# Kernel optimization log

Hardware: AMD Instinct MI355X
Metric: run time of the kernel (lower is better)

Reference implementation:

```python
"""Hybrid bidirectional encoder trunk: DEPTH layers with parallel head groups (Hymba-style).

Each layer:
  h = RMSNorm(x)
  z = h @ W_in  (one combined projection; columns split among the MLA group and the SWA group)
  MLA group : multi-head latent attention (low-rank q and kv latents, decoupled rotary key), dense and
              bidirectional, evaluated over 128-query blocks
  SWA group : windowed grouped-query attention (|i-j| <= 128) over banded 128-blocks, learned per-head
              sink logit, shared T5 relative-position bias
  x = x + W_o @ concat(RMSNorm(mla_out), RMSNorm(swa_out))
  x = x + ConvGLU(RMSNorm(x))      (gated MLP with centred depthwise conv, width 3, on the gate branch)
  x = x + sigmoid(x W_pg + b_pg) * (p[i] W_pp)   (per-layer input embedding)
Final RMSNorm.

Inputs: x (BATCH, SEQ, D_MODEL) f32, p (DEPTH, BATCH, SEQ, 256) f32, positions (BATCH, SEQ) int32,
plus parameters. Output: (BATCH, SEQ, D_MODEL).
"""
import math
import jax, jax.numpy as jnp
from jax import lax
import numpy as np

D_MODEL = 2048
BATCH = 2
SEQ = 16384
DEPTH = 2

PLE_DIM = 256
EPS = 1e-6
BLOCK = 128
MLA_HEADS = 8
MLA_NOPE = 128
MLA_ROPE = 64
MLA_V = 128
Q_RANK = 384
KV_RANK = 256
ROPE_THETA = 10000.0
SWA_HEADS = 8
SWA_KV_HEADS = 2
SWA_GROUP = SWA_HEADS // SWA_KV_HEADS
HEAD_DIM = 128
WINDOW = 128
NUM_BUCKETS = 32
T5_MAX_DISTANCE = 128
D_FF = 5504
CONV_W = 3
MLA_WIDTH = MLA_HEADS * MLA_V
SWA_WIDTH = SWA_HEADS * HEAD_DIM
MIX_WIDTH = MLA_WIDTH + SWA_WIDTH
IN_SPLITS = (Q_RANK, KV_RANK, MLA_ROPE, SWA_HEADS * HEAD_DIM, SWA_KV_HEADS * HEAD_DIM, SWA_KV_HEADS * HEAD_DIM)
IN_WIDTH = sum(IN_SPLITS)
IN_OFFSETS = tuple(int(v) for v in np.cumsum(IN_SPLITS)[:-1])
NEG = -1e30


def rmsnorm(x, g):
    x32 = x.astype(jnp.float32)
    y = x32 * lax.rsqrt(jnp.mean(x32 * x32, axis=-1, keepdims=True) + EPS)
    return (y * g.astype(jnp.float32)).astype(x.dtype)


def rope_tables(positions):
    inv_freq = ROPE_THETA ** (-jnp.arange(0, MLA_ROPE, 2, dtype=jnp.float32) / MLA_ROPE)
    ang = positions.astype(jnp.float32)[..., None] * inv_freq
    return jnp.cos(ang), jnp.sin(ang)


def apply_rope(t, cos, sin):
    t32 = t.astype(jnp.float32)
    t1, t2 = t32[..., : MLA_ROPE // 2], t32[..., MLA_ROPE // 2:]
    return jnp.concatenate([t1 * cos - t2 * sin, t1 * sin + t2 * cos], axis=-1).astype(t.dtype)


def t5_bucket(rel):
    half = NUM_BUCKETS // 2
    max_exact = half // 2
    ret = jnp.where(rel > 0, half, 0)
    n = jnp.abs(rel)
    nf = jnp.maximum(n, max_exact).astype(jnp.float32)
    large = max_exact + (jnp.log(nf / max_exact) / math.log(T5_MAX_DISTANCE / max_exact)
                         * (half - max_exact)).astype(jnp.int32)
    large = jnp.minimum(large, half - 1)
    return ret + jnp.where(n < max_exact, n, large)


def mla_attention(z_cq, z_ckv, z_kr, cq_norm, ckv_norm, w_uq, w_ukv, cos, sin):
    B, S = z_cq.shape[:2]
    nb = S // BLOCK
    q = (rmsnorm(z_cq, cq_norm) @ w_uq).reshape(B, S, MLA_HEADS, MLA_NOPE + MLA_ROPE)
    q_nope = q[..., :MLA_NOPE]
    q_rope = apply_rope(q[..., MLA_NOPE:], cos[:, :, None], sin[:, :, None])
    kv = (rmsnorm(z_ckv, ckv_norm) @ w_ukv).reshape(B, S, MLA_HEADS, MLA_NOPE + MLA_V)
    k_nope, v = kv[..., :MLA_NOPE], kv[..., MLA_NOPE:]
    k_rope = apply_rope(z_kr, cos, sin)
    scale = 1.0 / math.sqrt(MLA_NOPE + MLA_ROPE)
    qn_b = jnp.moveaxis(q_nope.reshape(B, nb, BLOCK, MLA_HEADS, MLA_NOPE), 1, 0)
    qr_b = jnp.moveaxis(q_rope.reshape(B, nb, BLOCK, MLA_HEADS, MLA_ROPE), 1, 0)

    def one_block(args):
        qn, qr = args
        s = (jnp.einsum('bqhd,bkhd->bhqk', qn, k_nope)
             + jnp.einsum('bqhd,bkd->bhqk', qr, k_rope)).astype(jnp.float32) * scale
        pr = jax.nn.softmax(s, axis=-1).astype(v.dtype)
        return jnp.einsum('bhqk,bkhd->bqhd', pr, v)

    o = lax.map(one_block, (qn_b, qr_b))
    return jnp.moveaxis(o, 0, 1).reshape(B, S, MLA_WIDTH)


def _neighbours(t):
    pad = [(0, 0), (1, 1)] + [(0, 0)] * (t.ndim - 2)
    tp = jnp.pad(t, pad)
    return jnp.concatenate([tp[:, :-2], tp[:, 1:-1], tp[:, 2:]], axis=2)


def swa_attention(q, k, v, positions, sink, t5_bias):
    B, S = q.shape[:2]
    nb = S // BLOCK
    qb = q.reshape(B, nb, BLOCK, SWA_KV_HEADS, SWA_GROUP, HEAD_DIM)
    kn = _neighbours(k.reshape(B, nb, BLOCK, SWA_KV_HEADS, HEAD_DIM))
    vn = _neighbours(v.reshape(B, nb, BLOCK, SWA_KV_HEADS, HEAD_DIM))
    pq = positions.reshape(B, nb, BLOCK)
    pk = _neighbours(pq)
    kidx = (jnp.arange(nb)[:, None] - 1) * BLOCK + jnp.arange(3 * BLOCK)[None, :]
    valid = (kidx >= 0) & (kidx < S)
    rel = pk[:, :, None, :] - pq[:, :, :, None]
    mask = (jnp.abs(rel) <= WINDOW) & valid[None, :, None, :]
    bias = jnp.take(t5_bias.T, t5_bucket(rel), axis=1)
    bias = bias.reshape(SWA_KV_HEADS, SWA_GROUP, B, nb, BLOCK, 3 * BLOCK).transpose(2, 3, 0, 1, 4, 5)
    scale = 1.0 / math.sqrt(HEAD_DIM)
    s = jnp.einsum('bnqhgd,bnkhd->bnhgqk', qb, kn).astype(jnp.float32) * scale + bias.astype(jnp.float32)
    s = jnp.where(mask[:, :, None, None], s, NEG)
    sk = sink.astype(jnp.float32).reshape(SWA_KV_HEADS, SWA_GROUP)[None, None, :, :, None, None]
    m = jnp.maximum(jnp.max(s, axis=-1, keepdims=True), sk)
    e = jnp.exp(s - m)
    pr = e / (jnp.sum(e, axis=-1, keepdims=True) + jnp.exp(sk - m))
    o = jnp.einsum('bnhgqk,bnkhd->bnqhgd', pr.astype(v.dtype), vn)
    return o.reshape(B, S, SWA_WIDTH)


def depthwise_conv3(t, w, b):
    tp = jnp.pad(t, ((0, 0), (1, 1), (0, 0)))
    return tp[:, :-2] * w[0] + tp[:, 1:-1] * w[1] + tp[:, 2:] * w[2] + b


def setup_inputs(seed: int = 0) -> dict:
    key = jax.random.key(seed)
    ks = iter(jax.random.split(key, 32))
    f32 = jnp.float32

    def nrm(shape, fan_in):
        return jax.random.normal(next(ks), shape, f32) * (fan_in ** -0.5)

    def gain(shape):
        return 1.0 + 0.02 * jax.random.normal(next(ks), shape, f32)

    x = jax.random.normal(next(ks), (BATCH, SEQ, D_MODEL), f32)
    p = jax.random.normal(next(ks), (DEPTH, BATCH, SEQ, PLE_DIM), f32)
    offs = jax.random.randint(next(ks), (BATCH, 1), 0, 1024, dtype=jnp.int32)
    positions = (jnp.arange(SEQ, dtype=jnp.int32)[None, :] + offs).astype(jnp.int32)
    return {
        "x": x,
        "p": p,
        "positions": positions,
        "attn_norm": gain((DEPTH, D_MODEL)),
        "w_in": nrm((DEPTH, D_MODEL, IN_WIDTH), D_MODEL),
        "cq_norm": gain((DEPTH, Q_RANK)),
        "ckv_norm": gain((DEPTH, KV_RANK)),
        "w_uq": nrm((DEPTH, Q_RANK, MLA_HEADS * (MLA_NOPE + MLA_ROPE)), Q_RANK),
        "w_ukv": nrm((DEPTH, KV_RANK, MLA_HEADS * (MLA_NOPE + MLA_V)), KV_RANK),
        "swa_sink": 0.5 * jax.random.normal(next(ks), (DEPTH, SWA_HEADS), f32),
        "t5_bias": 0.5 * jax.random.normal(next(ks), (NUM_BUCKETS, SWA_HEADS), f32),
        "mla_out_norm": gain((DEPTH, MLA_WIDTH)),
        "swa_out_norm": gain((DEPTH, SWA_WIDTH)),
        "w_o": nrm((DEPTH, MIX_WIDTH, D_MODEL), MIX_WIDTH),
        "ffn_norm": gain((DEPTH, D_MODEL)),
        "w_gate": nrm((DEPTH, D_MODEL, D_FF), D_MODEL),
        "w_up": nrm((DEPTH, D_MODEL, D_FF), D_MODEL),
        "conv_w": nrm((DEPTH, CONV_W, D_FF), CONV_W),
        "conv_b": 0.01 * jax.random.normal(next(ks), (DEPTH, D_FF), f32),
        "w_down": nrm((DEPTH, D_FF, D_MODEL), D_FF),
        "ple_gate_w": nrm((DEPTH, D_MODEL, D_MODEL), D_MODEL),
        "ple_gate_b": 0.01 * jax.random.normal(next(ks), (DEPTH, D_MODEL), f32),
        "ple_proj": nrm((DEPTH, PLE_DIM, D_MODEL), PLE_DIM),
        "final_norm": gain((D_MODEL,)),
    }


def reference(x, p, positions, attn_norm, w_in, cq_norm, ckv_norm, w_uq, w_ukv, swa_sink, t5_bias,
              mla_out_norm, swa_out_norm, w_o, ffn_norm, w_gate, w_up, conv_w, conv_b, w_down,
              ple_gate_w, ple_gate_b, ple_proj, final_norm):
    B, S = x.shape[:2]
    cos, sin = rope_tables(positions)
    for i in range(DEPTH):
        h = rmsnorm(x, attn_norm[i])
        z = h @ w_in[i]
        z_cq, z_ckv, z_kr, z_q, z_k, z_v = jnp.split(z, IN_OFFSETS, axis=-1)
        mla_o = mla_attention(z_cq, z_ckv, z_kr, cq_norm[i], ckv_norm[i], w_uq[i], w_ukv[i], cos, sin)
        swa_o = swa_attention(z_q.reshape(B, S, SWA_HEADS, HEAD_DIM),
                              z_k.reshape(B, S, SWA_KV_HEADS, HEAD_DIM),
                              z_v.reshape(B, S, SWA_KV_HEADS, HEAD_DIM),
                              positions, swa_sink[i], t5_bias)
        mixed = jnp.concatenate([rmsnorm(mla_o, mla_out_norm[i]), rmsnorm(swa_o, swa_out_norm[i])], axis=-1)
        x = x + mixed @ w_o[i]
        h2 = rmsnorm(x, ffn_norm[i])
        g = depthwise_conv3(h2 @ w_gate[i], conv_w[i], conv_b[i])
        x = x + (jax.nn.silu(g) * (h2 @ w_up[i])) @ w_down[i]
        x = x + jax.nn.sigmoid(x @ ple_gate_w[i] + ple_gate_b[i]) * (p[i] @ ple_proj[i])
    return rmsnorm(x, final_norm)
```

## Files before the change

kernel.hip:

```cpp
#include <hip/hip_runtime.h>
#include <hip/hip_cooperative_groups.h>
#include <cstdio>
#include <cstdint>
namespace cg = cooperative_groups;

#ifndef MK_PHMASK
#define MK_PHMASK 0xFFFFFFFFu
#endif
#define EN(k) (((MK_PHMASK) >> (k)) & 1u)
#ifndef MK_DUP
#define MK_DUP -1
#endif
#ifndef MK_MULTI
#define MK_MULTI 0
#endif

constexpr int BATCH = 2, SEQ = 16384, T = BATCH * SEQ, DM = 2048, DEPTH = 2, PLE = 256;
constexpr int QRANK = 384, KVRANK = 256, ROPE = 64, NH = 8;
constexpr int INW = 2240, ZW = 2304;
constexpr int OFF_CQ = 0, OFF_CKV = 384, OFF_KR = 640, OFF_SQ = 704, OFF_SK = 1728, OFF_SV = 1984;
constexpr int QW = 1536, KVW = 2048, FF = 5504, GUW = 2 * FF;
constexpr float EPS = 1e-6f;
constexpr int NPH_LAYER = 12, NPHASE = DEPTH * NPH_LAYER + 1;

// ... 273 lines not shown
        E(acc, cur, wr, wc, fr, fq);
        if (!has_next) break;
        float zz1; asm volatile("v_mov_b32 %0, 0" : "=v"(zz1));
#pragma unroll
        for (int a = 0; a < 2; ++a)
#pragma unroll
            for (int b = 0; b < 2; ++b)
#pragma unroll
                for (int m = 0; m < 4; ++m)
#pragma unroll
                    for (int n = 0; n < 2; ++n) acc[a][b][m][n] = (f32x4){zz1, zz1, zz1, zz1};
        cur = nxt; cA = nA; cB = nB; ++ui;
        if constexpr (ALIGN_EPI) { if (wr == 1) PG8_BAR; }
    }
    PG8_WAIT_V(0);
    if constexpr (!ALIGN_EPI) { if (wr == 0) PG8_BAR; }
    PG8_BAR;
#undef PG8_SA
#undef PG8_SB
#undef PG8_STAGE
#undef PG8_LDA
#undef PG8_LDB
#undef PG8_MMA
#undef PG8_WAIT_V
#undef PG8_WAIT_L
#undef PG8_BAR
#undef PG8_SCHED
}
}

namespace att {
constexpr int QBLK = 32, KVBLK = 64;
constexpr int SHM_V = 16384, SHM_K = 16384, SHM_KR = 8192;
constexpr int OFF_K = 0, OFF_KRL = OFF_K + 3 * SHM_K, OFF_V = OFF_KRL + 3 * SHM_KR, OFF_WSF = OFF_V + 3 * SHM_V, OFF_BT = OFF_WSF + 8 * 64 * 4, LDS_END = OFF_BT + 768 * 4;
constexpr float THR = 8.f, LOG2E = 1.4426950408889634f;
constexpr float SC_MLA = 0.07216878364870322f  , SC_SWA = 0.08838834764831845f  ;
#define KSWZ(row, colB) ((row) * 256 + ((colB) ^ (((row) & 7) << 4)))
#define KRSWZ(row, colB) ((row) * 128 + ((colB) ^ (((row) & 7) << 4)))
#define SBAR() __builtin_amdgcn_sched_barrier(0)
__device__ __forceinline__ int crow(int r, int hi) { return (r & 3) + 8 * (r >> 2) + 4 * hi; }

template <bool MLA>
__device__ __forceinline__ void partialSM(f32x16& p0, f32x16& p1, float& m_reg, float& mn, float& alpha) {
    constexpr float SCL = MLA ? SC_MLA : 1.f, C = SCL * LOG2E;
    float pmax = p0[0];
#pragma unroll
    for (int r = 1; r < 16; ++r) pmax = fmaxf(pmax, p0[r]);
#pragma unroll
    for (int r = 0; r < 16; ++r) pmax = fmaxf(pmax, p1[r]);
    { auto rr = __builtin_amdgcn_permlane32_swap(__float_as_uint(pmax), __float_as_uint(pmax), false, false);
      pmax = fmaxf(__uint_as_float(rr[0]), __uint_as_float(rr[1])); }
    if (__builtin_expect(__all(pmax - m_reg <= THR / SCL), 1)) { mn = m_reg; alpha = 1.f; }
    else { mn = fmaxf(m_reg, pmax); alpha = __builtin_amdgcn_exp2f((m_reg - mn) * C); m_reg = mn; }
    const float mnC = -mn * C;
#pragma unroll
    for (int r = 0; r < 16; ++r) p0[r] = fmaf(p0[r], C, mnC);
#pragma unroll
    for (int r = 0; r < 16; ++r) p1[r] = fmaf(p1[r], C, mnC);
#pragma unroll
    for (int r = 0; r < 16; ++r) p0[r] = __builtin_amdgcn_exp2f(p0[r]);
}
template <bool FIRST>
__device__ __forceinline__ void partialSM_mla(f32x16& p0, f32x16& p1, float& m_reg, f32x16& negm, float& alpha) {
    constexpr float THRL = THR * LOG2E;
    float pmax = p0[0];
#pragma unroll
    for (int r = 1; r < 16; ++r) pmax = fmaxf(pmax, p0[r]);
// ... 82 lines not shown
        if (MLA && s_ == 8) { LFIN(); PK4(p1, 8, pa3); }
        SBAR();
    }
    if (!MLA) { LFIN(); PK4(p1, 8, pa3); }
}
#undef PK4
#undef LFIN
__device__ __forceinline__ int v_st(int k, int c) { const int kk = (k & ~0xC) | ((k & 4) << 1) | ((k & 8) >> 1); return ((kk >> 3) * 4 + (c >> 5)) * 512 + ((kk & 7) * 32 + (c & 31)) * 2; }
__device__ __forceinline__ int v_rd_base(int lane) { return ((lane & 3) << 3) | (((lane >> 2) & 3) << 6) | (((lane >> 4) & 1) << 5) | (((lane >> 5) & 1) << 8); }
constexpr int v_rd_off(int d0, int ks, int half) { return d0 * 512 + ks * 4096 + half * 2048; }
template <int OFF> __device__ __forceinline__ s16x4 tr_read(int vb) {
    s16x4 r; asm volatile("ds_read_b64_tr_b16 %0, %1 offset:%2" : "=&v"(r) : "v"(vb), "i"(OFF) : "memory"); return r;
}
template <int KS> __device__ __forceinline__ void pv_ks(f32x16* o, int vb, bf16x8 pa) {
    const s16x4 l0 = tr_read<v_rd_off(0, KS, 0)>(vb), h0 = tr_read<v_rd_off(0, KS, 1)>(vb), l1 = tr_read<v_rd_off(1, KS, 0)>(vb), h1 = tr_read<v_rd_off(1, KS, 1)>(vb);
    const s16x4 l2 = tr_read<v_rd_off(2, KS, 0)>(vb), h2 = tr_read<v_rd_off(2, KS, 1)>(vb), l3 = tr_read<v_rd_off(3, KS, 0)>(vb), h3 = tr_read<v_rd_off(3, KS, 1)>(vb);
    asm volatile("s_waitcnt lgkmcnt(0)" ::: "memory"); SBAR();
#define PK(L, H) (bf16x8){L[0], L[1], L[2], L[3], H[0], H[1], H[2], H[3]}
    o[0] = __builtin_amdgcn_mfma_f32_32x32x16_bf16(pa, PK(l0, h0), o[0], 0, 0, 0);
    o[1] = __builtin_amdgcn_mfma_f32_32x32x16_bf16(pa, PK(l1, h1), o[1], 0, 0, 0);
    o[2] = __builtin_amdgcn_mfma_f32_32x32x16_bf16(pa, PK(l2, h2), o[2], 0, 0, 0);
    o[3] = __builtin_amdgcn_mfma_f32_32x32x16_bf16(pa, PK(l3, h3), o[3], 0, 0, 0);
#undef PK
}
__device__ __forceinline__ void pv_d0(f32x16* o, int vb, bf16x8 pa0, bf16x8 pa1, bf16x8 pa2, bf16x8 pa3) {
    pv_ks<0>(o, vb, pa0); pv_ks<1>(o, vb, pa1); pv_ks<2>(o, vb, pa2); pv_ks<3>(o, vb, pa3);
}
__device__ __forceinline__ void swa_fix(f32x16& p0, f32x16& p1, const float* bt, int relb, int hi) {
    const float* bp = bt + (relb + 384 + 4 * hi);
#pragma unroll
    for (int r = 0; r < 16; ++r) { const int c = (r & 3) + 8 * (r >> 2); p0[r] = fmaf(p0[r], SC_SWA, bp[c]); p1[r] = fmaf(p1[r], SC_SWA, bp[c + 32]); }
}

template <bool MLA, int ldq, int ldk, int ldo>
__device__ __forceinline__ void attn_unit(const bf16_t* Qb, const bf16_t* Kh, const bf16_t* Vh, const bf16_t* Krh,
                                          bf16_t* Ob, const int NT, char* lds, const int rel0, const float sink, const int wave_s) {
    constexpr int NQ = MLA ? 12 : 8;
    int tid_ = tid_now(wave_s); asm volatile("" : "+v"(tid_));
    const int tid = tid_, wid = tid >> 6, lane = tid & 63, r32 = lane & 31, hi = lane >> 5;
    const int widu = __builtin_amdgcn_readfirstlane(wid);
    LAS unsigned char* ldsl = (LAS unsigned char*)lds;
    char* V_lds = lds + OFF_V; char* K_lds = lds + OFF_K; char* Kr_lds = lds + OFF_KRL;
    float* ws = (float*)(lds + OFF_WSF) + wid * 64; float* li_l = ws; float* al_l = ws + 32;
    const float* bt = (const float*)(lds + OFF_BT);
    float m_reg = MLA ? -1e30f : sink, l_reg = MLA ? 0.f : 1.f; f32x16 o[4] = {}; bf16x8 qr[NQ];
    const bf16_t* Qw = Qb + (long)(wid * QBLK + r32) * ldq + hi * 8;
#pragma unroll
    for (int d0 = 0; d0 < NQ; ++d0) qr[d0] = *(const GAS bf16x8*)(Qw + d0 * 16);
    int koff, voff, kroff;
    { const int b = wid * 1024 + lane * 16;
      { const int row = b >> 8, cB = (b & 255) ^ ((row & 7) << 4); koff = row * ldk + (cB >> 1); }
      { const int sub = b >> 9, kk = (sub >> 2) * 8 + ((b & 511) >> 6), c = (sub & 3) * 32 + ((b & 63) >> 1), k = (kk & ~0xC) | ((kk & 4) << 1) | ((kk & 8) >> 1); voff = k * ldk + c; }
      { const int row = b >> 7, cB = (b & 127) ^ ((row & 7) << 4); kroff = row * ROPE + (cB >> 1); } }
    const int vb0 = (int)(uintptr_t)V_lds + v_rd_base(lane);
    const int relq = rel0 - wid * QBLK - r32;
#define DMA_K(t, s) do { const bf16_t* kp_ = Kh + (long)(t) * KVBLK * ldk; \
    __builtin_amdgcn_global_load_lds((const unsigned*)(kp_ + koff), (LAS unsigned*)(ldsl + OFF_K + (s) * SHM_K + widu * 1024), 16, 0, 0); \
    __builtin_amdgcn_global_load_lds((const unsigned*)(kp_ + 32 * ldk + koff), (LAS unsigned*)(ldsl + OFF_K + (s) * SHM_K + 8192 + widu * 1024), 16, 0, 0); \
    if constexpr (MLA) __builtin_amdgcn_global_load_lds((const unsigned*)(Krh + (long)(t) * KVBLK * ROPE + kroff), (LAS unsigned*)(ldsl + OFF_KRL + (s) * SHM_KR + widu * 1024), 16, 0, 0); } while (0)
#define DMA_V(t, s) do { const bf16_t* vp_ = Vh + (long)(t) * KVBLK * ldk; \
    __builtin_amdgcn_global_load_lds((const unsigned*)(vp_ + voff), (LAS unsigned*)(ldsl + OFF_V + (s) * SHM_V + widu * 1024), 16, 0, 0); \
    __builtin_amdgcn_global_load_lds((const unsigned*)(vp_ + 32 * ldk + voff), (LAS unsigned*)(ldsl + OFF_V + (s) * SHM_V + 8192 + widu * 1024), 16, 0, 0); } while (0)
#define WAITBAR_FULL() asm volatile("s_waitcnt vmcnt(0) lgkmcnt(0)\n\ts_barrier" ::: "memory")
#define WAITBAR_G1() do { if constexpr (MLA) asm volatile("s_waitcnt vmcnt(5) lgkmcnt(0)\n\ts_barrier" ::: "memory"); else asm volatile("s_waitcnt vmcnt(4) lgkmcnt(0)\n\ts_barrier" ::: "memory"); } while (0)
#define WAITBAR_G2() do { if constexpr (MLA) asm volatile("s_waitcnt vmcnt(10) lgkmcnt(0)\n\ts_barrier" ::: "memory"); else asm volatile("s_waitcnt vmcnt(8) lgkmcnt(0)\n\ts_barrier" ::: "memory"); } while (0)
#define RESC(a) do { if (__any((a) < 1.f)) { if (hi == 0) al_l[r32] = (a); asm volatile("s_waitcnt lgkmcnt(0)" ::: "memory"); \
    _Pragma("unroll") for (int d = 0; d < 4; ++d) _Pragma("unroll") for (int r = 0; r < 16; ++r) o[d][r] *= al_l[crow(r, hi)]; } } while (0)
#define FIX(P0, P1, t) do { if constexpr (!MLA) swa_fix(P0, P1, bt, relq + (t) * KVBLK, hi); } while (0)
#define ROT() do { sp = sc; sc = sn; sn = (sn == 2) ? 0 : sn + 1; } while (0)
    f32x16 pA0, pA1, pB0, pB1; float mnA, mnB, alA, alB, ps0; bf16x8 pa0, pa1, pa2, pa3;
    f32x16 negm = f32x16{}; if constexpr (MLA) { m_reg = 0.f; asm volatile("" : "+v"(negm)); }
#define PSM(P0, P1, MN, AL, FIRST) do { if constexpr (MLA) partialSM_mla<FIRST>(P0, P1, m_reg, negm, AL); else partialSM<false>(P0, P1, m_reg, MN, AL); pack_p0(P0, pa0, pa1, ps0); } while (0)
    int sp = 2, sc = 0, sn = 1;
    DMA_K(0, 0); DMA_K(1, 1); DMA_V(0, 0); DMA_K(2, 2); DMA_V(1, 1);
    WAITBAR_G2();
    qkt<MLA>(pA0, pA1, K_lds, Kr_lds, qr, r32, hi, negm); FIX(pA0, pA1, 0); PSM(pA0, pA1, mnA, alA, true);
    WAITBAR_G1();
    DMA_K(3, 0); DMA_V(2, 2);
    ROT();
    for (int j = 1; j + 1 < NT; j += 2) {
        SBAR(); qkt_fin<MLA>(pB0, pB1, K_lds + sc * SHM_K, Kr_lds + sc * SHM_KR, qr, r32, hi, negm, pA1, alA, l_reg, ps0, pa2, pa3); FIX(pB0, pB1, j); SBAR();
        pv_d0(o, vb0 + sp * SHM_V, pa0, pa1, pa2, pa3); PSM(pB0, pB1, mnB, alB, false);
        RESC(alB);
        WAITBAR_G1();
        if (j + 3 < NT) DMA_K(j + 3, sc); DMA_V(j + 2, sp);
        ROT();
        SBAR(); qkt_fin<MLA>(pA0, pA1, K_lds + sc * SHM_K, Kr_lds + sc * SHM_KR, qr, r32, hi, negm, pB1, alB, l_reg, ps0, pa2, pa3); FIX(pA0, pA1, j + 1); SBAR();
        pv_d0(o, vb0 + sp * SHM_V, pa0, pa1, pa2, pa3); PSM(pA0, pA1, mnA, alA, false);
        RESC(alA);
        if (j + 3 < NT) { WAITBAR_G1(); } else { WAITBAR_FULL(); }
        if (j + 4 < NT) DMA_K(j + 4, sc); if (j + 3 < NT) DMA_V(j + 3, sp);
        ROT();
    }
    SBAR(); qkt_fin<MLA>(pB0, pB1, K_lds + sc * SHM_K, Kr_lds + sc * SHM_KR, qr, r32, hi, negm, pA1, alA, l_reg, ps0, pa2, pa3); FIX(pB0, pB1, NT - 1); SBAR();
    pv_d0(o, vb0 + sp * SHM_V, pa0, pa1, pa2, pa3); PSM(pB0, pB1, mnB, alB, false);
    RESC(alB);
    fin_p1(pB1, alB, l_reg, ps0, pa2, pa3); SBAR();
    pv_d0(o, vb0 + sc * SHM_V, pa0, pa1, pa2, pa3);
    if (hi == 0) li_l[r32] = l_reg; asm volatile("s_waitcnt lgkmcnt(0)" ::: "memory");
    float rli[16];
#pragma unroll
    for (int r = 0; r < 16; ++r) rli[r] = __builtin_amdgcn_rcpf(li_l[crow(r, hi)]);
    bf16_t* Ow = Ob + (long)(wid * QBLK) * ldo;
#pragma unroll
    for (int r = 0; r < 16; ++r) { const int orow = crow(r, hi);
#pragma unroll
        for (int d0 = 0; d0 < 4; ++d0) *(GAS bf16_t*)(Ow + (long)orow * ldo + d0 * 32 + r32) = (bf16_t)(cvt_pk_bf16(o[d0][r] * rli[r], 0.f) & 0xffffu); }
    WAITBAR_FULL();
#undef DMA_K
#undef DMA_V
#undef WAITBAR_FULL
#undef WAITBAR_G1
#undef WAITBAR_G2
#undef RESC
#undef FIX
#undef ROT
#undef PSM
}
}

#define XB_TMO      128
#define XB_XCNT(j)  (256  + 64 * (j))
#define XB_XSUB(j)  (1280 + 64 * (j))
#define XB_XGEN(j)  (2304 + 64 * (j))
#define XB_TOP      3328
#define XB_TOPGEN   3392
#define XCD_BAR_WORDS 3456
#define XB_SPIN_CAP (1u << 22)
__device__ __forceinline__ unsigned xb_ld(unsigned* p)              { return __hip_atomic_load(p, __ATOMIC_RELAXED, __HIP_MEMORY_SCOPE_AGENT); }
__device__ __forceinline__ unsigned xb_add(unsigned* p, unsigned v) { return __hip_atomic_fetch_add(p, v, __ATOMIC_RELAXED, __HIP_MEMORY_SCOPE_AGENT); }
__device__ __forceinline__ unsigned xb_xcc_id() { return (unsigned)__builtin_amdgcn_s_getreg((3 << 11) | 20) & 0xFu; }
#define XB_SPIN(cond, bar) do { unsigned _sp = 0; while (cond) { __builtin_amdgcn_s_sleep(1); \
    if ((++_sp & 255u) == 0u) { if (xb_ld(&(bar)[XB_TMO])) break; if (_sp > XB_SPIN_CAP) { atomicAdd(&(bar)[XB_TMO], 1u); break; } } } } while (0)
struct XcdBarrier { unsigned* bar; unsigned x; volatile LAS unsigned* st; };
__device__ __forceinline__ XcdBarrier xcd_barrier_post(unsigned* bar, volatile LAS unsigned* st, int wave_s) {
    XcdBarrier b; b.bar = bar; b.x = xb_xcc_id(); b.st = st;
// ... 13 lines not shown
    }
    nloc = mine > 0u ? mine : 1u; nx = cnt > 0u ? cnt : 1u;
}
__device__ __forceinline__ void xcd_barrier(const XcdBarrier& b, int wave_s) {
    asm volatile("s_waitcnt vmcnt(0)" ::: "memory");
    __syncthreads();
    if (tid_now(wave_s) == 0) {
        unsigned* bar = b.bar;
        __builtin_amdgcn_s_waitcnt(0);
        unsigned nloc = b.st[0], nx = b.st[1];
        if (nloc == 0u) { xcd_barrier_complete(bar, b.x, nloc, nx); b.st[0] = nloc; b.st[1] = nx; }
        const unsigned old = xb_add(&bar[XB_XSUB(b.x)], 1u);
        const unsigned gen = old / nloc;
        if (old + 1u == (gen + 1u) * nloc) {
            __builtin_amdgcn_fence(__ATOMIC_RELEASE, "agent");
            asm volatile("s_waitcnt vmcnt(0)" ::: "memory");
            const unsigned og = xb_add(&bar[XB_TOP], 1u);
            const unsigned tg = og / nx;
            if (og + 1u == (tg + 1u) * nx) xb_add(&bar[XB_TOPGEN], 1u);
            else XB_SPIN(xb_ld(&bar[XB_TOPGEN]) == tg, bar);
            __builtin_amdgcn_fence(__ATOMIC_ACQUIRE, "agent");
            xb_add(&bar[XB_XGEN(b.x)], 1u);
            asm volatile("s_waitcnt vmcnt(0)" ::: "memory");
        } else {
            XB_SPIN(xb_ld(&bar[XB_XGEN(b.x)]) == gen, bar);
            __builtin_amdgcn_fence(__ATOMIC_ACQUIRE, "agent");
            asm volatile("s_waitcnt vmcnt(0)" ::: "memory");
        }
    }
    __syncthreads();
}

constexpr int NWAVES = 8;
constexpr int LDS_BYTES = 147456, LDSCTL_OFF = 131072;
static_assert(att::LDS_END <= pg8::STAGE_BYTES && pg8::STAGE_BYTES <= LDS_BYTES, "LDS map");

struct Args {
    const float* x; const float* p; const int* pos;
    const float* attn_norm; const float* w_in; const float* cq_norm; const float* ckv_norm; const float* w_uq; const float* w_ukv;
    const float* sink; const float* t5; const float* mla_on; const float* swa_on; const float* w_o; const float* ffn_norm;
    const float* w_gate; const float* w_up; const float* conv_w; const float* conv_b; const float* w_down;
    const float* pg_w; const float* pg_b; const float* pp_w; const float* final_norm;
    float* out; unsigned char* ws; int ph_lo, ph_hi;
};

template <int MODE>
__device__ __forceinline__ void transpose_item(const float* W, int K, int N, bf16_t* WT, int row_off, const float* kscale, LAS float* scr, int item, int lane) {
    const int nblk = N / 32, kb = item / nblk, nb = item % nblk, k0 = 64 * kb, n0 = 32 * nb;
    float tv[32];
#pragma unroll
    for (int i = 0; i < 32; ++i) { const int kk = 2 * i + (lane >> 5); tv[i] = *(const GAS float*)(W + (size_t)(k0 + kk) * N + n0 + (lane & 31)); }
#pragma unroll
    for (int i = 0; i < 32; ++i) { const int kk = 2 * i + (lane >> 5); float v = tv[i]; if (kscale) v *= kscale[k0 + kk]; scr[kk * 33 + (lane & 31)] = v; }
    asm volatile("s_waitcnt lgkmcnt(0)" ::: "memory");
    const int c = lane & 7;
#pragma unroll
    for (int j = 0; j < 4; ++j) { const int n = (lane >> 3) + 8 * j; const LAS float* s = scr + (8 * c) * 33 + n;
        u32x4 o; o.x = cvt_pk_bf16(s[0 * 33], s[1 * 33]); o.y = cvt_pk_bf16(s[2 * 33], s[3 * 33]); o.z = cvt_pk_bf16(s[4 * 33], s[5 * 33]); o.w = cvt_pk_bf16(s[6 * 33], s[7 * 33]);
        int nn = n0 + n;
        if (MODE == 1) { const int h = nn / 192, d = nn % 192; if (d >= 128) { const int e = d - 128; nn = h * 192 + 128 + 2 * (e & 31) + (e >> 5); } }
        if (MODE == 2) nn = (nn >> 7) * 256 + (nn & 127);
        *(GAS u32x4*)(WT + (size_t)(row_off + nn) * K + k0 + 8 * c) = o; }
    asm volatile("s_waitcnt lgkmcnt(0)" ::: "memory");
}

__device__ __forceinline__ int t5_bucket(int rel) {
    const int ret = rel > 0 ? 16 : 0; const int n = rel < 0 ? -rel : rel;
    if (n < 8) return ret + n;
// ... 6 lines not shown
    cg::grid_group grid = cg::this_grid();
    const int G = gridDim.x, bx = blockIdx.x;
    const int vcu = (G % 8 == 0) ? (bx % 8) * (G / 8) + bx / 8 : bx;
    const int NGW = G * NWAVES;
    const int wave_s = __builtin_amdgcn_readfirstlane((int)threadIdx.x >> 6);
    { volatile LAS unsigned* ctl = (volatile LAS unsigned*)((LAS unsigned char*)lds + LDSCTL_OFF); const int t0 = tid_now(wave_s); if (t0 < 16) ctl[t0] = 0u; }
    __syncthreads();
    const XcdBarrier xbar = xcd_barrier_post((unsigned*)(a.ws + WS_BAR), (volatile LAS unsigned*)((LAS unsigned char*)lds + LDSCTL_OFF) + 8, wave_s);
    bool first_seam = true;
#define PHASE_IDS() int tid_ = tid_now(wave_s); asm volatile("" : "+v"(tid_)); const int tid = tid_, lane = tid & 63, wave = __builtin_amdgcn_readfirstlane(tid >> 6), gw = vcu * NWAVES + wave; (void)tid; (void)lane; (void)gw
    for (int ph2 = a.ph_lo * 2; ph2 < a.ph_hi * 2; ++ph2) {
        const int ph = ph2 >> 1;
        if (MK_DUP < 0 && (ph2 & 1)) continue;
        if (MK_DUP >= 0 && (ph2 & 1) && (ph % NPH_LAYER != MK_DUP || ph == NPHASE - 1)) continue;
        if (ph != NPHASE - 1 && ph % NPH_LAYER == 7) continue;
        if (ph2 > a.ph_lo * 2) { if (first_seam) { grid.sync(); first_seam = false; } else xcd_barrier(xbar, wave_s); }
    unsigned char* ws = a.ws; asm volatile("" : "+s"(ws));
    u64_t* ssq0 = (u64_t*)(ws + WS_SSQ0); u64_t* ssq1 = (u64_t*)(ws + WS_SSQ1); bf16_t* XB0 = (bf16_t*)(ws + WS_XB0); bf16_t* XB1 = (bf16_t*)(ws + WS_XB1);
    float* rsq = (float*)(ws + WS_RSQ); float* rskv = (float*)(ws + WS_RSKV); float* cst = (float*)(ws + WS_COS); float* snt = (float*)(ws + WS_SIN);
    bf16_t* KR = (bf16_t*)(ws + WS_KR); bf16_t* PB = (bf16_t*)(ws + WS_PB);
    bf16_t* Win_t = (bf16_t*)(ws + W_IN); bf16_t* Wuq_t = (bf16_t*)(ws + W_UQ); bf16_t* Wukv_t = (bf16_t*)(ws + W_UKV); bf16_t* Wo_t = (bf16_t*)(ws + W_O);
    bf16_t* Wgu_t = (bf16_t*)(ws + W_GU); bf16_t* Wd_t = (bf16_t*)(ws + W_D); bf16_t* Wpg_t = (bf16_t*)(ws + W_PG); bf16_t* Wpp_t = (bf16_t*)(ws + W_PP);
    bf16_t* H = (bf16_t*)(ws + WS_H); bf16_t* Z = (bf16_t*)(ws + WS_Z); bf16_t* Q = (bf16_t*)(ws + WS_Q); bf16_t* KV = (bf16_t*)(ws + WS_KV);
    bf16_t* ACT = (bf16_t*)(ws + WS_ACT); bf16_t* SBG = (bf16_t*)(ws + WS_SBG); bf16_t* SBU = (bf16_t*)(ws + WS_SBU); bf16_t* PG = (bf16_t*)(ws + WS_PG);
    LAS unsigned char* ldsl = (LAS unsigned char*)lds;

        const int L = ph / NPH_LAYER, q = (ph == NPHASE - 1) ? 99 : ph % NPH_LAYER;
        const float* xin = (L == 0) ? a.x : a.out;
        if (q == 0 && EN(0)) {
            PHASE_IDS();
            LAS float* scr = (LAS float*)(ldsl + wave * 16384);
            constexpr int I_IN = (DM / 64) * (INW / 32), I_UQ = (QRANK / 64) * (QW / 32), I_UKV = (KVRANK / 64) * (KVW / 32), I_O = (DM / 64) * (DM / 32),
                          I_G = (DM / 64) * (FF / 32), I_D = (FF / 64) * (DM / 32), I_PG = I_O, I_PP = (PLE / 64) * (DM / 32);
            constexpr int NITEMS = I_IN + I_UQ + I_UKV + I_O + 2 * I_G;
            (void)I_D; (void)I_PG; (void)I_PP;
            for (int it = gw; it < NITEMS; it += NGW) {
                int r = it;
                if (r < I_IN) { transpose_item<0>(a.w_in + (size_t)L * DM * INW, DM, INW, Win_t, 0, a.attn_norm + L * DM, scr, r, lane); continue; } r -= I_IN;
                if (r < I_UQ) { transpose_item<1>(a.w_uq + (size_t)L * QRANK * QW, QRANK, QW, Wuq_t, 0, a.cq_norm + L * QRANK, scr, r, lane); continue; } r -= I_UQ;
                if (r < I_UKV) { transpose_item<0>(a.w_ukv + (size_t)L * KVRANK * KVW, KVRANK, KVW, Wukv_t, 0, a.ckv_norm + L * KVRANK, scr, r, lane); continue; } r -= I_UKV;
                if (r < I_O) { transpose_item<0>(a.w_o + (size_t)L * DM * DM, DM, DM, Wo_t, 0, nullptr, scr, r, lane); continue; } r -= I_O;
                if (r < I_G) { transpose_item<2>(a.w_gate + (size_t)L * DM * FF, DM, FF, Wgu_t, 0, a.ffn_norm + L * DM, scr, r, lane); continue; } r -= I_G;
                transpose_item<2>(a.w_up + (size_t)L * DM * FF, DM, FF, Wgu_t, 128, a.ffn_norm + L * DM, scr, r, lane);
            }
            { const unsigned z0 = opaque_zero(); const u32x4 zv = {z0, z0, z0, z0};
              for (int i = gw * 64 + lane; i < (ZW - INW) * DM / 8; i += NGW * 64) *(u32x4*)(Win_t + (size_t)INW * DM + (size_t)i * 8) = zv; }
        }
        if (q == 0 && L == 0 && EN(7)) {
            PHASE_IDS();
            for (int m = gw; m < T; m += NGW) { const GAS f32x4* xr = (const GAS f32x4*)(a.x + (size_t)m * DM) + lane; f32x4 v[8]; float sm = 0.f;
#pragma unroll
                for (int j = 0; j < 8; ++j) { v[j] = xr[64 * j]; sm += (v[j].x * v[j].x + v[j].y * v[j].y) + (v[j].z * v[j].z + v[j].w * v[j].w); }
                sm = wave_sum(sm, lane); if (lane == 0) ssq0[m] = (u64_t)(sm * SSQ_FX + 0.5f);
                GAS u32x2* o8 = (GAS u32x2*)(XB0 + (size_t)m * DM) + lane;
#pragma unroll
                for (int j = 0; j < 8; ++j) { u32x2 w; w.x = cvt_pk_bf16(v[j].x, v[j].y); w.y = cvt_pk_bf16(v[j].z, v[j].w); o8[64 * j] = w; } }
        }
        if (q == 0) { }
        else if (q == 1 && EN(1)) {
            pg8::Gemm g{XB0, Win_t, T, ZW, DM, DM}; pg8::StaticOrder S; S.init(T, ZW, G, bx);
            pg8::EpiBf16 E{Z, ZW, nullptr, ssq0};
            pg8::gemm_phase<pg8::EpiBf16, true>(ldsl, g, S, E, wave_s);
            { const int nwg = (T / 256) * (ZW / 256), rounds = (nwg + G - 1) / G, nI0 = rounds * G - nwg;
              const bool idle = (nI0 == 0) || ((long)(rounds - 1) * G + bx >= nwg);
              if (idle) { PHASE_IDS(); (void)tid;
                const int nI = nI0 == 0 ? G : nI0, ib = nI0 == 0 ? bx : bx - (G - nI0);
                const int gwI = ib * NWAVES + wave, NGWI = nI * NWAVES;
                LAS float* scr = (LAS float*)(ldsl + wave * 16384);
                constexpr int I_D = (FF / 64) * (DM / 32), I_PG = (DM / 64) * (DM / 32), I_PP = (PLE / 64) * (DM / 32);
                for (int it = gwI; it < I_D + I_PG + I_PP; it += NGWI) { int r = it;
                    if (r < I_D) { transpose_item<0>(a.w_down + (size_t)L * FF * DM, FF, DM, Wd_t, 0, nullptr, scr, r, lane); continue; } r -= I_D;
                    if (r < I_PG) { transpose_item<0>(a.pg_w + (size_t)L * DM * DM, DM, DM, Wpg_t, 0, nullptr, scr, r, lane); continue; } r -= I_PG;
                    transpose_item<0>(a.pp_w + (size_t)L * PLE * DM, PLE, DM, Wpp_t, 0, nullptr, scr, r, lane); }
                const float* pl = a.p + (size_t)L * T * PLE;
                for (size_t i = (size_t)gwI * 64 + lane; i < (size_t)T * PLE / 8; i += (size_t)NGWI * 64) { const f32x4 v0 = *(const GAS f32x4*)(pl + i * 8), v1 = *(const GAS f32x4*)(pl + i * 8 + 4);
                    u32x4 w; w.x = cvt_pk_bf16(v0[0], v0[1]); w.y = cvt_pk_bf16(v0[2], v0[3]); w.z = cvt_pk_bf16(v1[0], v1[1]); w.w = cvt_pk_bf16(v1[2], v1[3]); *(GAS u32x4*)(PB + i * 8) = w; } } }
        }
        else if (q == 2 && EN(2)) {
            PHASE_IDS();
            for (int m = gw; m < T; m += NGW) { const bf16_t* zr = Z + (size_t)m * ZW;
                float s1 = 0.f, s2 = 0.f;
                if (lane < 48) { const u32x4 w = *(const u32x4*)(zr + OFF_CQ + lane * 8);
#pragma unroll
                    for (int i = 0; i < 4; ++i) { const float lo = bf_lo(w[i]), hi = bf_hi(w[i]); s1 += lo * lo + hi * hi; } }
                if (lane < 32) { const u32x4 w = *(const u32x4*)(zr + OFF_CKV + lane * 8);
#pragma unroll
                    for (int i = 0; i < 4; ++i) { const float lo = bf_lo(w[i]), hi = bf_hi(w[i]); s2 += lo * lo + hi * hi; } }
                s1 = wave_sum(s1, lane); s2 = wave_sum(s2, lane);
                if (lane == 0) { rsq[m] = rsqrtf(s1 * (1.f / QRANK) + EPS); rskv[m] = rsqrtf(s2 * (1.f / KVRANK) + EPS); ssq0[m] = 0ull; ssq1[m] = 0ull; }
                if (lane < 32) { float c, s;
                    if (L == 0) { double invf = 1.0, bb = 0.7498942093324559;
#pragma unroll
                        for (int bit = 0; bit < 5; ++bit) { if ((lane >> bit) & 1) invf *= bb; bb *= bb; }
                        const double rev = (double)a.pos[m] * invf * 0.15915494309189535; const float fr = (float)(rev - rint(rev));
                        c = __builtin_amdgcn_cosf(fr); s = __builtin_amdgcn_sinf(fr); cst[(size_t)m * 32 + lane] = c; snt[(size_t)m * 32 + lane] = s; }
                    else { c = cst[(size_t)m * 32 + lane]; s = snt[(size_t)m * 32 + lane]; }
                    const float k1 = __uint_as_float((unsigned)zr[OFF_KR + lane] << 16), k2 = __uint_as_float((unsigned)zr[OFF_KR + 32 + lane] << 16);
                    *(unsigned*)(KR + (size_t)m * ROPE + 2 * lane) = cvt_pk_bf16(k1 * c - k2 * s, k1 * s + k2 * c); } }
        }
        else if (q == 3 && EN(3)) {
            { pg8::Gemm g{Z + OFF_CQ, Wuq_t, T, QW, QRANK, ZW}; pg8::StaticOrder S; S.init(T, QW, G, bx);
              pg8::EpiQ E{Q, rsq, cst, snt};
              pg8::gemm_phase<pg8::EpiQ, true>(ldsl, g, S, E, wave_s); }
            { pg8::Gemm g{Z + OFF_CKV, Wukv_t, T, KVW, KVRANK, ZW}; pg8::StaticOrder S; S.init(T, KVW, G, bx);
              pg8::EpiBf16 E{KV, KVW, rskv, nullptr};
              pg8::gemm_phase<pg8::EpiBf16, true>(ldsl, g, S, E, wave_s); }
        }
        else if (q == 4 && EN(4)) {
            constexpr int NQB = SEQ / 256, NU = BATCH * NH * NQB;
            for (int u = vcu; u < NU; u += G) { const int bh = u / NQB, qb = u % NQB, b = bh / NH, h = bh % NH; const size_t row0 = (size_t)b * SEQ;
                att::attn_unit<true, QW, KVW, DM>(Q + (row0 + (size_t)qb * 256) * QW + h * 192, KV + row0 * KVW + h * 256, KV + row0 * KVW + h * 256 + 128, KR + row0 * ROPE,
                                        H + (row0 + (size_t)qb * 256) * DM + h * 128, SEQ / 64, (char*)lds, 0, 0.f, wave_s); }
            for (int u = vcu; u < NU; u += G) { PHASE_IDS(); const int bh = u / NQB, qb = u % NQB, b = bh / NH, h = bh % NH, kvh = h >> 2; const size_t row0 = (size_t)b * SEQ;
                const int q0 = qb * 256, key0 = q0 >= 128 ? q0 - 128 : 0, kend = (q0 + 384 <= SEQ) ? q0 + 384 : SEQ, NT = (kend - key0) / 64;
                for (int i = tid; i < 768; i += NWAVES * 64) { const int rel = i - 384; ((float*)(lds + att::OFF_BT))[i] = (rel >= -128 && rel <= 128) ? a.t5[t5_bucket(rel) * NH + h] : -1e30f; }
                __syncthreads();
                att::attn_unit<false, ZW, ZW, DM>(Z + (row0 + q0) * ZW + OFF_SQ + h * 128, Z + (row0 + key0) * ZW + OFF_SK + kvh * 128, Z + (row0 + key0) * ZW + OFF_SV + kvh * 128, nullptr,
                                         H + (row0 + q0) * DM + 1024 + h * 128, NT, (char*)lds, key0 - q0, a.sink[L * NH + h], wave_s); }
        }
        else if (q == 5 && EN(5)) {
            PHASE_IDS();
            f32x4 gv[4][2];
#pragma unroll
            for (int j = 0; j < 4; ++j) { const int col = (lane + 64 * j) * 8; const float* gs = (col < 1024) ? a.mla_on + L * 1024 + col : a.swa_on + L * 1024 + (col - 1024);
                gv[j][0] = *(const f32x4*)gs; gv[j][1] = *(const f32x4*)(gs + 4); }
            for (int m = gw; m < T; m += NGW) { u32x4* hr = (u32x4*)(H + (size_t)m * DM) + lane; u32x4 w[4]; float s1 = 0.f, s2 = 0.f;
#pragma unroll
                for (int j = 0; j < 4; ++j) { w[j] = hr[64 * j]; float s = 0.f;
#pragma unroll
                    for (int i = 0; i < 4; ++i) { const float lo = bf_lo(w[j][i]), hi = bf_hi(w[j][i]); s += lo * lo + hi * hi; }
                    if (j < 2) s1 += s; else s2 += s; }
                s1 = wave_sum(s1, lane); s2 = wave_sum(s2, lane);
                const float r1 = rsqrtf(s1 * (1.f / 1024) + EPS), r2 = rsqrtf(s2 * (1.f / 1024) + EPS);
#pragma unroll
                for (int j = 0; j < 4; ++j) { const float rr = j < 2 ? r1 : r2; u32x4 o;
#pragma unroll
                    for (int i = 0; i < 4; ++i) { const float g0 = (i < 2) ? gv[j][0][2 * i] : gv[j][1][2 * i - 4], g1 = (i < 2) ? gv[j][0][2 * i + 1] : gv[j][1][2 * i - 3];
                        o[i] = cvt_pk_bf16(bf_lo(w[j][i]) * rr * g0, bf_hi(w[j][i]) * rr * g1); }
                    hr[64 * j] = o; } }
        }
        else if (q == 6 && EN(6)) {
            pg8::Gemm g{H, Wo_t, T, DM, DM, DM}; pg8::StaticOrder S; S.init(T, DM, G, bx);
            pg8::EpiRes E{a.x, (L == 0) ? nullptr : XB0, nullptr, XB1, ssq1};
            pg8::gemm_phase<pg8::EpiRes, true>(ldsl, g, S, E, wave_s);
        }
        else if (q == 8 && EN(8)) {
            pg8::Gemm g{XB1, Wgu_t, T, GUW, DM, DM}; pg8::StaticOrder S; S.init(T, GUW, G, bx);
            pg8::EpiGU E{ACT, SBG, SBU, a.conv_w + (size_t)L * 3 * FF, a.conv_b + (size_t)L * FF, (LAS float*)(ldsl + 132096), ssq1};
            pg8::gemm_phase<pg8::EpiGU, true>(ldsl, g, S, E, wave_s);
        }
        else if (q == 9 && EN(9)) {
// ... 83 lines not shown
```

Measured before the change: 11.64 ms.

## Share SWA K/V tiles across GQA head group and move weight prep into setup phase

Sliding-window attention units are regrouped so that one workgroup handles all four query heads sharing a KV head over 64 query rows. Each K/V tile is then loaded once for the whole group instead of once per head, and the T5 bias table is expanded to four per-head copies. Separately, the transposes of the down, PLE-gate and PLE-projection weights and the bf16 conversion of p move from idle workgroups in the input-GEMM phase into the initial setup phase, and the LDS control offset is adjusted. This trades fewer, larger attention units and a fixed 6-tile key span, clamped at the sequence end, for less redundant KV traffic. It also gives up overlapping the weight transposes with the GEMM.

```diff
diff --git a/kernel.hip b/kernel.hip
--- a/kernel.hip
+++ b/kernel.hip
@@ -329,7 +329,7 @@
 namespace att {
 constexpr int QBLK = 32, KVBLK = 64;
 constexpr int SHM_V = 16384, SHM_K = 16384, SHM_KR = 8192;
-constexpr int OFF_K = 0, OFF_KRL = OFF_K + 3 * SHM_K, OFF_V = OFF_KRL + 3 * SHM_KR, OFF_WSF = OFF_V + 3 * SHM_V, OFF_BT = OFF_WSF + 8 * 64 * 4, LDS_END = OFF_BT + 768 * 4;
+constexpr int OFF_K = 0, OFF_KRL = OFF_K + 3 * SHM_K, OFF_V = OFF_KRL + 3 * SHM_KR, OFF_WSF = OFF_V + 3 * SHM_V, OFF_BT = OFF_WSF + 8 * 64 * 4, LDS_END = OFF_BT + 4 * 768 * 4;
 constexpr float THR = 8.f, LOG2E = 1.4426950408889634f;
 constexpr float SC_MLA = 0.07216878364870322f  , SC_SWA = 0.08838834764831845f  ;
 #define KSWZ(row, colB) ((row) * 256 + ((colB) ^ (((row) & 7) << 4)))
@@ -478,7 +478,7 @@
     for (int r = 0; r < 16; ++r) { const int c = (r & 3) + 8 * (r >> 2); p0[r] = fmaf(p0[r], SC_SWA, bp[c]); p1[r] = fmaf(p1[r], SC_SWA, bp[c + 32]); }
 }
 
-template <bool MLA, int ldq, int ldk, int ldo>
+template <bool MLA, int ldq, int ldk, int ldo, bool GQA4 = false>
 __device__ __forceinline__ void attn_unit(const bf16_t* Qb, const bf16_t* Kh, const bf16_t* Vh, const bf16_t* Krh,
                                           bf16_t* Ob, const int NT, char* lds, const int rel0, const float sink, const int wave_s) {
     constexpr int NQ = MLA ? 12 : 8;
@@ -488,9 +488,9 @@
     LAS unsigned char* ldsl = (LAS unsigned char*)lds;
     char* V_lds = lds + OFF_V; char* K_lds = lds + OFF_K; char* Kr_lds = lds + OFF_KRL;
     float* ws = (float*)(lds + OFF_WSF) + wid * 64; float* li_l = ws; float* al_l = ws + 32;
-    const float* bt = (const float*)(lds + OFF_BT);
+    const float* bt = (const float*)(lds + OFF_BT) + (GQA4 ? (wid >> 1) * 768 : 0);
     float m_reg = MLA ? -1e30f : sink, l_reg = MLA ? 0.f : 1.f; f32x16 o[4] = {}; bf16x8 qr[NQ];
-    const bf16_t* Qw = Qb + (long)(wid * QBLK + r32) * ldq + hi * 8;
+    const bf16_t* Qw = GQA4 ? Qb + (long)((wid & 1) * QBLK + r32) * ldq + (wid >> 1) * 128 + hi * 8 : Qb + (long)(wid * QBLK + r32) * ldq + hi * 8;
 #pragma unroll
     for (int d0 = 0; d0 < NQ; ++d0) qr[d0] = *(const GAS bf16x8*)(Qw + d0 * 16);
     int koff, voff, kroff;
@@ -499,7 +499,7 @@
       { const int sub = b >> 9, kk = (sub >> 2) * 8 + ((b & 511) >> 6), c = (sub & 3) * 32 + ((b & 63) >> 1), k = (kk & ~0xC) | ((kk & 4) << 1) | ((kk & 8) >> 1); voff = k * ldk + c; }
       { const int row = b >> 7, cB = (b & 127) ^ ((row & 7) << 4); kroff = row * ROPE + (cB >> 1); } }
     const int vb0 = (int)(uintptr_t)V_lds + v_rd_base(lane);
-    const int relq = rel0 - wid * QBLK - r32;
+    const int relq = rel0 - (GQA4 ? (wid & 1) : wid) * QBLK - r32;
 #define DMA_K(t, s) do { const bf16_t* kp_ = Kh + (long)(t) * KVBLK * ldk; \
     __builtin_amdgcn_global_load_lds((const unsigned*)(kp_ + koff), (LAS unsigned*)(ldsl + OFF_K + (s) * SHM_K + widu * 1024), 16, 0, 0); \
     __builtin_amdgcn_global_load_lds((const unsigned*)(kp_ + 32 * ldk + koff), (LAS unsigned*)(ldsl + OFF_K + (s) * SHM_K + 8192 + widu * 1024), 16, 0, 0); \
@@ -547,7 +547,7 @@
     float rli[16];
 #pragma unroll
     for (int r = 0; r < 16; ++r) rli[r] = __builtin_amdgcn_rcpf(li_l[crow(r, hi)]);
-    bf16_t* Ow = Ob + (long)(wid * QBLK) * ldo;
+    bf16_t* Ow = GQA4 ? Ob + (long)((wid & 1) * QBLK) * ldo + (wid >> 1) * 128 : Ob + (long)(wid * QBLK) * ldo;
 #pragma unroll
     for (int r = 0; r < 16; ++r) { const int orow = crow(r, hi);
 #pragma unroll
@@ -627,8 +627,8 @@
 }
 
 constexpr int NWAVES = 8;
-constexpr int LDS_BYTES = 147456, LDSCTL_OFF = 131072;
-static_assert(att::LDS_END <= pg8::STAGE_BYTES && pg8::STAGE_BYTES <= LDS_BYTES, "LDS map");
+constexpr int LDS_BYTES = 147456, LDSCTL_OFF = 147200;
+static_assert(att::LDS_END <= LDSCTL_OFF && pg8::STAGE_BYTES + 1024 + 4096 <= LDSCTL_OFF && LDSCTL_OFF + 256 <= LDS_BYTES, "LDS map");
 
 struct Args {
     const float* x; const float* p; const int* pos;
@@ -701,8 +701,7 @@
             LAS float* scr = (LAS float*)(ldsl + wave * 16384);
             constexpr int I_IN = (DM / 64) * (INW / 32), I_UQ = (QRANK / 64) * (QW / 32), I_UKV = (KVRANK / 64) * (KVW / 32), I_O = (DM / 64) * (DM / 32),
                           I_G = (DM / 64) * (FF / 32), I_D = (FF / 64) * (DM / 32), I_PG = I_O, I_PP = (PLE / 64) * (DM / 32);
-            constexpr int NITEMS = I_IN + I_UQ + I_UKV + I_O + 2 * I_G;
-            (void)I_D; (void)I_PG; (void)I_PP;
+            constexpr int NITEMS = I_IN + I_UQ + I_UKV + I_O + 2 * I_G + I_D + I_PG + I_PP;
             for (int it = gw; it < NITEMS; it += NGW) {
                 int r = it;
                 if (r < I_IN) { transpose_item<0>(a.w_in + (size_t)L * DM * INW, DM, INW, Win_t, 0, a.attn_norm + L * DM, scr, r, lane); continue; } r -= I_IN;
@@ -710,10 +709,16 @@
                 if (r < I_UKV) { transpose_item<0>(a.w_ukv + (size_t)L * KVRANK * KVW, KVRANK, KVW, Wukv_t, 0, a.ckv_norm + L * KVRANK, scr, r, lane); continue; } r -= I_UKV;
                 if (r < I_O) { transpose_item<0>(a.w_o + (size_t)L * DM * DM, DM, DM, Wo_t, 0, nullptr, scr, r, lane); continue; } r -= I_O;
                 if (r < I_G) { transpose_item<2>(a.w_gate + (size_t)L * DM * FF, DM, FF, Wgu_t, 0, a.ffn_norm + L * DM, scr, r, lane); continue; } r -= I_G;
-                transpose_item<2>(a.w_up + (size_t)L * DM * FF, DM, FF, Wgu_t, 128, a.ffn_norm + L * DM, scr, r, lane);
+                if (r < I_G) { transpose_item<2>(a.w_up + (size_t)L * DM * FF, DM, FF, Wgu_t, 128, a.ffn_norm + L * DM, scr, r, lane); continue; } r -= I_G;
+                if (r < I_D) { transpose_item<0>(a.w_down + (size_t)L * FF * DM, FF, DM, Wd_t, 0, nullptr, scr, r, lane); continue; } r -= I_D;
+                if (r < I_PG) { transpose_item<0>(a.pg_w + (size_t)L * DM * DM, DM, DM, Wpg_t, 0, nullptr, scr, r, lane); continue; } r -= I_PG;
+                transpose_item<0>(a.pp_w + (size_t)L * PLE * DM, PLE, DM, Wpp_t, 0, nullptr, scr, r, lane);
             }
             { const unsigned z0 = opaque_zero(); const u32x4 zv = {z0, z0, z0, z0};
               for (int i = gw * 64 + lane; i < (ZW - INW) * DM / 8; i += NGW * 64) *(u32x4*)(Win_t + (size_t)INW * DM + (size_t)i * 8) = zv; }
+            { const float* pl = a.p + (size_t)L * T * PLE;
+              for (size_t i = (size_t)gw * 64 + lane; i < (size_t)T * PLE / 8; i += (size_t)NGW * 64) { const f32x4 v0 = *(const f32x4*)(pl + i * 8), v1 = *(const f32x4*)(pl + i * 8 + 4);
+                  u32x4 w; w.x = cvt_pk_bf16(v0[0], v0[1]); w.y = cvt_pk_bf16(v0[2], v0[3]); w.z = cvt_pk_bf16(v1[0], v1[1]); w.w = cvt_pk_bf16(v1[2], v1[3]); *(u32x4*)(PB + i * 8) = w; } }
         }
         if (q == 0 && L == 0 && EN(7)) {
             PHASE_IDS();
@@ -730,20 +735,6 @@
             pg8::Gemm g{XB0, Win_t, T, ZW, DM, DM}; pg8::StaticOrder S; S.init(T, ZW, G, bx);
             pg8::EpiBf16 E{Z, ZW, nullptr, ssq0};
             pg8::gemm_phase<pg8::EpiBf16, true>(ldsl, g, S, E, wave_s);
-            { const int nwg = (T / 256) * (ZW / 256), rounds = (nwg + G - 1) / G, nI0 = rounds * G - nwg;
-              const bool idle = (nI0 == 0) || ((long)(rounds - 1) * G + bx >= nwg);
-              if (idle) { PHASE_IDS(); (void)tid;
-                const int nI = nI0 == 0 ? G : nI0, ib = nI0 == 0 ? bx : bx - (G - nI0);
-                const int gwI = ib * NWAVES + wave, NGWI = nI * NWAVES;
-                LAS float* scr = (LAS float*)(ldsl + wave * 16384);
-                constexpr int I_D = (FF / 64) * (DM / 32), I_PG = (DM / 64) * (DM / 32), I_PP = (PLE / 64) * (DM / 32);
-                for (int it = gwI; it < I_D + I_PG + I_PP; it += NGWI) { int r = it;
-                    if (r < I_D) { transpose_item<0>(a.w_down + (size_t)L * FF * DM, FF, DM, Wd_t, 0, nullptr, scr, r, lane); continue; } r -= I_D;
-                    if (r < I_PG) { transpose_item<0>(a.pg_w + (size_t)L * DM * DM, DM, DM, Wpg_t, 0, nullptr, scr, r, lane); continue; } r -= I_PG;
-                    transpose_item<0>(a.pp_w + (size_t)L * PLE * DM, PLE, DM, Wpp_t, 0, nullptr, scr, r, lane); }
-                const float* pl = a.p + (size_t)L * T * PLE;
-                for (size_t i = (size_t)gwI * 64 + lane; i < (size_t)T * PLE / 8; i += (size_t)NGWI * 64) { const f32x4 v0 = *(const GAS f32x4*)(pl + i * 8), v1 = *(const GAS f32x4*)(pl + i * 8 + 4);
-                    u32x4 w; w.x = cvt_pk_bf16(v0[0], v0[1]); w.y = cvt_pk_bf16(v0[2], v0[3]); w.z = cvt_pk_bf16(v1[0], v1[1]); w.w = cvt_pk_bf16(v1[2], v1[3]); *(GAS u32x4*)(PB + i * 8) = w; } } }
         }
         else if (q == 2 && EN(2)) {
             PHASE_IDS();
@@ -780,12 +771,12 @@
             for (int u = vcu; u < NU; u += G) { const int bh = u / NQB, qb = u % NQB, b = bh / NH, h = bh % NH; const size_t row0 = (size_t)b * SEQ;
                 att::attn_unit<true, QW, KVW, DM>(Q + (row0 + (size_t)qb * 256) * QW + h * 192, KV + row0 * KVW + h * 256, KV + row0 * KVW + h * 256 + 128, KR + row0 * ROPE,
                                         H + (row0 + (size_t)qb * 256) * DM + h * 128, SEQ / 64, (char*)lds, 0, 0.f, wave_s); }
-            for (int u = vcu; u < NU; u += G) { PHASE_IDS(); const int bh = u / NQB, qb = u % NQB, b = bh / NH, h = bh % NH, kvh = h >> 2; const size_t row0 = (size_t)b * SEQ;
-                const int q0 = qb * 256, key0 = q0 >= 128 ? q0 - 128 : 0, kend = (q0 + 384 <= SEQ) ? q0 + 384 : SEQ, NT = (kend - key0) / 64;
-                for (int i = tid; i < 768; i += NWAVES * 64) { const int rel = i - 384; ((float*)(lds + att::OFF_BT))[i] = (rel >= -128 && rel <= 128) ? a.t5[t5_bucket(rel) * NH + h] : -1e30f; }
+            for (int u = vcu; u < NU; u += G) { PHASE_IDS(); const int bk = u >> 8, qb64 = u & 255, b = bk >> 1, kvh = bk & 1; const size_t row0 = (size_t)b * SEQ;
+                const int q0 = qb64 * 64; int key0 = q0 >= 128 ? q0 - 128 : 0; if (key0 > SEQ - 384) key0 = SEQ - 384;
+                for (int i = tid; i < 4 * 768; i += NWAVES * 64) { const int hh = i / 768, rel = (i - hh * 768) - 384; ((float*)(lds + att::OFF_BT))[i] = (rel >= -128 && rel <= 128) ? a.t5[t5_bucket(rel) * NH + kvh * 4 + hh] : -1e30f; }
                 __syncthreads();
-                att::attn_unit<false, ZW, ZW, DM>(Z + (row0 + q0) * ZW + OFF_SQ + h * 128, Z + (row0 + key0) * ZW + OFF_SK + kvh * 128, Z + (row0 + key0) * ZW + OFF_SV + kvh * 128, nullptr,
-                                         H + (row0 + q0) * DM + 1024 + h * 128, NT, (char*)lds, key0 - q0, a.sink[L * NH + h], wave_s); }
+                att::attn_unit<false, ZW, ZW, DM, true>(Z + (row0 + q0) * ZW + OFF_SQ + kvh * 512, Z + (row0 + key0) * ZW + OFF_SK + kvh * 128, Z + (row0 + key0) * ZW + OFF_SV + kvh * 128, nullptr,
+                                         H + (row0 + q0) * DM + 1024 + kvh * 512, 6, (char*)lds, key0 - q0, a.sink[L * NH + kvh * 4 + (wave_s >> 1)], wave_s); }
         }
         else if (q == 5 && EN(5)) {
             PHASE_IDS();
```

Result: no change. 11.63 ms, median of 2 (-0.1%).
